# Optimization experiments

Hardware: AMD Instinct MI355X
Metric: run time of the kernel (lower is better)

The kernel has to match this reference:

```python
import jax, jax.numpy as jnp
from jax import lax
import numpy as np

D_MODEL = 1024
BATCH = 16
SEQ = 2048
DEPTH = 1

GRID_W = 64
CTX_LEN = 256
ATT_HEADS = 8
ATT_KV_HEADS = 2
ATT_GROUP = ATT_HEADS // ATT_KV_HEADS
ATT_HEAD_DIM = 64
ATT_WIDTH = ATT_HEADS * ATT_HEAD_DIM
ATT_KV_WIDTH = ATT_KV_HEADS * ATT_HEAD_DIM
WINDOW = 128
BLOCK = 128
ROPE_BASE = 10000.0
HG_WIDTH = D_MODEL // 2
HG_EXPAND = 128
HG_HEADS = HG_WIDTH // HG_EXPAND
CHUNK = 64
D_FF = 2816
N_MOD = 9
IN_WIDTH = ATT_WIDTH + 2 * ATT_KV_WIDTH + 5 * HG_WIDTH + 2 * D_MODEL
EPS = 1e-6
NEG_INF = -1e30


def rmsnorm(x, g):
    x32 = x.astype(jnp.float32)
    y = x32 * lax.rsqrt(jnp.mean(x32 * x32, axis=-1, keepdims=True) + EPS)
    return (y * g.astype(jnp.float32)).astype(x.dtype)


def swiglu(h, w_in, w_out):
    gate, up = jnp.split(h @ w_in, 2, axis=-1)
    return (jax.nn.silu(gate) * up) @ w_out


def ada_pre(z, g, shift, scale):
    return rmsnorm(z, g) * (1 + scale) + shift


def ada_post(z, y, g, gate, w):
    return z + w * gate * rmsnorm(y, g)


def rope_1d(x, pos):
    half = x.shape[-1] // 2
    freqs = ROPE_BASE ** (-jnp.arange(half, dtype=jnp.float32) / half)
    ang = pos.astype(jnp.float32)[:, None] * freqs[None, :]
    cos, sin = jnp.cos(ang).astype(x.dtype), jnp.sin(ang).astype(x.dtype)
    x1, x2 = x[..., :half], x[..., half:]
    return jnp.concatenate([x1 * cos - x2 * sin, x1 * sin + x2 * cos], axis=-1)


def rope_2d(x, row, col):
    h = x.shape[-1] // 2
    return jnp.concatenate([rope_1d(x[..., :h], row), rope_1d(x[..., h:], col)], axis=-1)


def split_in(p):
    sizes = (ATT_WIDTH, ATT_KV_WIDTH, ATT_KV_WIDTH, HG_WIDTH, HG_WIDTH, HG_WIDTH, HG_WIDTH, HG_WIDTH, D_MODEL, D_MODEL)
    points = [int(v) for v in np.cumsum(sizes)[:-1]]
    return jnp.split(p, points, axis=-1)


def q_heads(z):
    B, T, _ = z.shape
    return z.reshape(B, T, ATT_KV_HEADS, ATT_GROUP, ATT_HEAD_DIM).transpose(0, 2, 3, 1, 4)


def kv_heads(z):
    B, T, _ = z.shape
    return z.reshape(B, T, ATT_KV_HEADS, ATT_HEAD_DIM).transpose(0, 2, 1, 3)


def hg_heads(z):
    B, T, _ = z.shape
    return z.reshape(B, T, HG_HEADS, HG_EXPAND).transpose(0, 2, 1, 3)


def hg_merge(o):
    B, H, T, d = o.shape
    return o.transpose(0, 2, 1, 3).reshape(B, T, H * d)


def softmax_with_sink(logits, sink):
    sink_col = jnp.broadcast_to(sink, logits.shape[:-1] + (1,))
    p = jax.nn.softmax(jnp.concatenate([logits, sink_col], axis=-1), axis=-1)
    return p[..., :-1]


def window_attention(q, k, v, kc, vc, sink):
    B, KVH, G, T, hd = q.shape
    nb = T // BLOCK
    scale = hd ** -0.5
    qb = q.reshape(B, KVH, G, nb, BLOCK, hd)

    def band(z):
        zp = jnp.pad(z, ((0, 0), (0, 0), (BLOCK, BLOCK), (0, 0))).reshape(B, KVH, nb + 2, BLOCK, hd)
        return jnp.concatenate([zp[:, :, :nb], zp[:, :, 1:nb + 1], zp[:, :, 2:]], axis=3)

    kb, vb = band(k), band(v)
    blk = jnp.arange(nb)[:, None, None] * BLOCK
    qpos = blk + jnp.arange(BLOCK)[None, :, None]
    kpos = blk - BLOCK + jnp.arange(3 * BLOCK)[None, None, :]
    valid = (jnp.abs(kpos - qpos) <= WINDOW) & (kpos >= 0) & (kpos < T)
    s_band = jnp.einsum('bkgnqd,bknsd->bkgnqs', qb, kb).astype(jnp.float32) * scale
    s_band = jnp.where(valid, s_band, NEG_INF)
    s_ctx = jnp.einsum('bkgnqd,bksd->bkgnqs', qb, kc).astype(jnp.float32) * scale
    sink_b = sink.astype(jnp.float32).reshape(KVH, G)[None, :, :, None, None, None]
    p = softmax_with_sink(jnp.concatenate([s_band, s_ctx], axis=-1), sink_b).astype(v.dtype)
    o = (jnp.einsum('bkgnqs,bknsd->bkgnqd', p[..., :3 * BLOCK], vb)
         + jnp.einsum('bkgnqs,bksd->bkgnqd', p[..., 3 * BLOCK:], vc))
    return o.reshape(B, KVH, G, T, hd).transpose(0, 3, 1, 2, 4).reshape(B, T, KVH * G * hd)


def context_attention(qc, kc, vc, sink):
    B, KVH, G, L, hd = qc.shape
    s = jnp.einsum('bkgqd,bksd->bkgqs', qc, kc).astype(jnp.float32) * (hd ** -0.5)
    sink_b = sink.astype(jnp.float32).reshape(KVH, G)[None, :, :, None, None]
    p = softmax_with_sink(s, sink_b).astype(vc.dtype)
    o = jnp.einsum('bkgqs,bksd->bkgqd', p, vc)
    return o.transpose(0, 3, 1, 2, 4).reshape(B, L, KVH * G * hd)


def gated_scan(q, k, v, logf, s0):
    B, H, T, dk = q.shape
    dv = v.shape[-1]
    n = T // CHUNK

    def chunks(z):
        return jnp.moveaxis(z.reshape(B, H, n, CHUNK, z.shape[-1]), 2, 0)

    tril = jnp.tril(jnp.ones((CHUNK, CHUNK), dtype=bool))

    def step(S, inp):
        qc, kc, vc, lf = inp
        b = jnp.cumsum(lf, axis=-2)
        o_inter = jnp.einsum('bhtd,bhde->bhte', qc * jnp.exp(b), S)
        diff = b[:, :, :, None, :] - b[:, :, None, :, :]
        decay = jnp.where(tril[:, :, None], jnp.exp(jnp.minimum(diff, 0.0)), 0.0)
        scores = jnp.einsum('bhtsd,bhsd->bhts', qc[:, :, :, None, :] * decay, kc)
        o_intra = jnp.einsum('bhts,bhse->bhte', scores, vc)
        b_last = b[:, :, -1:, :]
        k_dec = kc * jnp.exp(b_last - b)
        S_new = jnp.exp(b_last[:, :, 0, :])[..., None] * S + jnp.einsum('bhsd,bhse->bhde', k_dec, vc)
        return S_new, o_inter + o_intra

    S_fin, o = lax.scan(step, s0, (chunks(q), chunks(k), chunks(v), chunks(logf)))
    return jnp.moveaxis(o, 0, 2).reshape(B, H, T, dv), S_fin


def hgrn_bidir(q, v, lf_f, k_f, lf_b, k_b, s0_f, s0_b):
    flip = lambda z: jnp.flip(z, axis=2)
    o_f, s_f = gated_scan(q, k_f, v, lf_f, s0_f)
    o_b, s_b = gated_scan(flip(q), flip(k_b), flip(v), flip(lf_b), s0_b)
    return o_f + flip(o_b), s_f, s_b


def hg_forget(z, lb):
    f = lb + (1.0 - lb) * jax.nn.sigmoid(z.astype(jnp.float32))
    return hg_heads(jnp.log(f)), hg_heads(1.0 - f)


def mixer(h, hc, w_in, sink, lb_f, lb_b, g_hnorm, w_o_attn, w_o_hgrn, w_out, need_ctx):
    B, T, _ = h.shape
    rows = T // GRID_W
    row = jnp.repeat(jnp.arange(rows, dtype=jnp.int32), GRID_W)
    col = jnp.tile(jnp.arange(GRID_W, dtype=jnp.int32), rows)
    f32 = jnp.float32
    aq, ak, av, hq, hff, hfb, hi, hg, ga, gh = split_in(h @ w_in)
    aqc, akc, avc, hqc, hffc, hfbc, hic, hgc, gac, ghc = split_in(hc @ w_in)
    q = rope_2d(q_heads(aq), row, col)
    k = rope_2d(kv_heads(ak), row, col)
    kc, vc = kv_heads(akc), kv_heads(avc)
    o_att = window_attention(q, k, kv_heads(av), kc, vc, sink)
    qhc = hg_heads(jax.nn.silu(hqc.astype(f32)))
    vhc = hg_heads(hic.astype(f32))
    lfc_f, kc_f = hg_forget(hffc, lb_f)
    lfc_b, kc_b = hg_forget(hfbc, lb_b)
    s0 = jnp.zeros((B, HG_HEADS, HG_EXPAND, HG_EXPAND), f32)
    o_hc, s_f, s_b = hgrn_bidir(qhc, vhc, lfc_f, kc_f, lfc_b, kc_b, s0, s0)
    qh = hg_heads(jax.nn.silu(hq.astype(f32)))
    vh = hg_heads(hi.astype(f32))
    lf_f, k_f = hg_forget(hff, lb_f)
    lf_b, k_b = hg_forget(hfb, lb_b)
    o_h, _, _ = hgrn_bidir(qh, vh, lf_f, k_f, lf_b, k_b, s_f, s_b)

    def readout(o, gate):
        return rmsnorm(hg_merge(o), g_hnorm).astype(gate.dtype) * jax.nn.silu(gate)

    def merge(o_a, o_r, g_a, g_r):
        return (jax.nn.sigmoid(g_a) * (o_a @ w_o_attn) + jax.nn.sigmoid(g_r) * (o_r @ w_o_hgrn)) @ w_out

    y = merge(o_att, readout(o_h, hg), ga, gh)
    if not need_ctx:
        return y, None
    o_attc = context_attention(q_heads(aqc), kc, vc, sink)
    yc = merge(o_attc, readout(o_hc, hgc), gac, ghc)
    return y, yc


def setup_inputs(seed: int = 0) -> dict:
    key = jax.random.key(seed)
    ks = jax.random.split(key, 20)
    f32 = jnp.float32

    def nrm(k, shape, scale):
        return jax.random.normal(k, shape, f32) * scale

    D = D_MODEL
    return {
        'x': nrm(ks[0], (BATCH, SEQ, D), 1.0),
        'c': nrm(ks[1], (BATCH, D), 1.0),
        'ctx': nrm(ks[2], (BATCH, CTX_LEN, D), 1.0),
        'c_ctx': nrm(ks[3], (D,), 1.0),
        'w_ada': nrm(ks[4], (DEPTH, D, N_MOD * D), 0.5 * D ** -0.5),
        'b_ada': nrm(ks[5], (DEPTH, N_MOD * D), 0.02),
        'norm_pre': 1.0 + nrm(ks[6], (DEPTH, 3, D), 0.02),
        'norm_post': 1.0 + nrm(ks[7], (DEPTH, 3, D), 0.02),
        'ffn1_w_in': nrm(ks[8], (DEPTH, D, 2 * D_FF), D ** -0.5),
        'ffn1_w_out': nrm(ks[9], (DEPTH, D_FF, D), D_FF ** -0.5),
        'ffn2_w_in': nrm(ks[10], (DEPTH, D, 2 * D_FF), D ** -0.5),
        'ffn2_w_out': nrm(ks[11], (DEPTH, D_FF, D), D_FF ** -0.5),
        'mix_w_in': nrm(ks[12], (DEPTH, D, IN_WIDTH), D ** -0.5),
        'attn_sink': nrm(ks[13], (DEPTH, ATT_HEADS), 0.5),
        'hgrn_lb_fwd': nrm(ks[14], (DEPTH + 1, HG_WIDTH), 0.5),
        'hgrn_lb_bwd': nrm(ks[15], (DEPTH + 1, HG_WIDTH), 0.5),
        'hgrn_norm': 1.0 + nrm(ks[16], (DEPTH, HG_WIDTH), 0.02),
        'w_o_attn': nrm(ks[17], (DEPTH, ATT_WIDTH, D), ATT_WIDTH ** -0.5),
        'w_o_hgrn': nrm(ks[18], (DEPTH, HG_WIDTH, D), HG_WIDTH ** -0.5),
        'w_out': nrm(ks[19], (DEPTH, D, D), D ** -0.5),
    }


def reference(x, c, ctx, c_ctx, w_ada, b_ada, norm_pre, norm_post, ffn1_w_in, ffn1_w_out,
              ffn2_w_in, ffn2_w_out, mix_w_in, attn_sink, hgrn_lb_fwd, hgrn_lb_bwd, hgrn_norm,
              w_o_attn, w_o_hgrn, w_out):
    B, T, D = x.shape
    lb_f_all = jnp.cumsum(jax.nn.softmax(hgrn_lb_fwd.astype(jnp.float32), axis=0), axis=0)
    lb_b_all = jnp.cumsum(jax.nn.softmax(hgrn_lb_bwd.astype(jnp.float32), axis=0), axis=0)
    xc = ctx
    for l in range(DEPTH):
        need_ctx = l < DEPTH - 1
        mod = (jax.nn.silu(c) @ w_ada[l] + b_ada[l]).reshape(B, N_MOD, 1, D)
        mod_c = (jax.nn.silu(c_ctx) @ w_ada[l] + b_ada[l]).reshape(N_MOD, D)
        m = [mod[:, j] for j in range(N_MOD)]
        mc = [mod_c[j] for j in range(N_MOD)]
        h = ada_pre(x, norm_pre[l, 0], m[0], m[1])
        x = ada_post(x, swiglu(h, ffn1_w_in[l], ffn1_w_out[l]), norm_post[l, 0], m[2], 0.5)
        hc = ada_pre(xc, norm_pre[l, 0], mc[0], mc[1])
        xc = ada_post(xc, swiglu(hc, ffn1_w_in[l], ffn1_w_out[l]), norm_post[l, 0], mc[2], 0.5)
        h = ada_pre(x, norm_pre[l, 1], m[3], m[4])
        hc = ada_pre(xc, norm_pre[l, 1], mc[3], mc[4])
        y, yc = mixer(h, hc, mix_w_in[l], attn_sink[l], lb_f_all[l], lb_b_all[l], hgrn_norm[l],
                      w_o_attn[l], w_o_hgrn[l], w_out[l], need_ctx)
        x = ada_post(x, y, norm_post[l, 1], m[5], 1.0)
        h = ada_pre(x, norm_pre[l, 2], m[6], m[7])
        x = ada_post(x, swiglu(h, ffn2_w_in[l], ffn2_w_out[l]), norm_post[l, 2], m[8], 0.5)
        if need_ctx:
            xc = ada_post(xc, yc, norm_post[l, 1], mc[5], 1.0)
            hc = ada_pre(xc, norm_pre[l, 2], mc[6], mc[7])
# ... rest of the reference not shown
```

## Files before the change

### kernel.hip

```cpp
#include <hip/hip_runtime.h>
#include <hip/hip_cooperative_groups.h>
#include <cstdio>
namespace cg = cooperative_groups;

#ifndef MULTI_LAUNCH
#define MULTI_LAUNCH 0
#endif

#ifndef PHASE_MASK
#define PHASE_MASK 0xffff
#endif
#define PH_ON(n) (((PHASE_MASK) >> (n)) & 1)
#define LAS __attribute__((address_space(3)))
typedef unsigned short bf16_t;
typedef short bf16x8 __attribute__((ext_vector_type(8)));
typedef float f32x4 __attribute__((ext_vector_type(4)));
typedef unsigned u32x4 __attribute__((ext_vector_type(4)));
typedef unsigned u32x2 __attribute__((ext_vector_type(2)));

constexpr int D = 1024, NB = 16, T = 2048, L = 256, MLAT = NB * T, MCTX = NB * L, MALL = MLAT + MCTX;
constexpr int DFF = 2816, INW = 5376, NMOD = 9;
constexpr float EPS = 1e-6f;
constexpr int NPH = 16;
constexpr int LDS_BYTES = 139264 + 16;
// ... 378 lines not shown
#define CV_BAR() do { asm volatile("s_waitcnt lgkmcnt(0)" ::: "memory"); __builtin_amdgcn_s_barrier(); asm volatile("" ::: "memory"); } while (0)
    TileDesc cur = tile_desc(p, ws, first, set); f32x4 v0, v1; TILE_LOAD(cur, v0, v1);
    for (int t = first; t < ntiles; t += stride) {
        TileDesc nxt = cur; f32x4 n0 = v0, n1 = v1;
        if (t + stride < ntiles) { nxt = tile_desc(p, ws, t + stride, set); TILE_LOAD(nxt, n0, n1); }
#pragma unroll
        for (int j = 0; j < 4; ++j) { tl[kk * 65 + n4 + j] = v0[j]; tl[(kk + 32) * 65 + n4 + j] = v1[j]; }
        CV_BAR();
        {
            const int ntn = cur.N >> 6, tk = cur.tile / ntn, tn = cur.tile - tk * ntn, k0 = tk * 64, n0c = tn * 64;
            const int n = tid >> 3, ks = tid & 7; float v[8];
#pragma unroll
            for (int j = 0; j < 8; ++j) v[j] = tl[(ks * 8 + j) * 65 + n];
            int col = n0c + n, row = col;
            if (cur.mapmode == 1) { const int bj = col >= DFF ? 1 : 0, rem = col - bj * DFF; row = (rem >> 7) * 256 + bj * 128 + (rem & 127); }
            if (cur.mapmode == 2 && col < 640) { const int i32 = col & 31; row = (col & ~31) + 8 * ((i32 >> 2) & 3) + 4 * (i32 >> 4) + (i32 & 3); }
            u32x4 w; w.x = cvt_pk_bf16(v[0], v[1]); w.y = cvt_pk_bf16(v[2], v[3]); w.z = cvt_pk_bf16(v[4], v[5]); w.w = cvt_pk_bf16(v[6], v[7]);
            *(u32x4*)(cur.Bt + (size_t)row * cur.K + k0 + ks * 8) = w;
        }
        CV_BAR();
        cur = nxt; v0 = n0; v1 = n1;
    }
    __syncthreads();
#undef TILE_LOAD
#undef CV_BAR
}

__device__ __forceinline__ void mod_partial_item(const Params& p, int item, LAS float* sl, int tid) {
    const int ks = item / 18, chunk = item - ks * 18, col = chunk * 512 + tid;
    for (int i = tid; i < 17 * 64; i += 512) { const int b = i >> 6, kk = i & 63; const float cv = b < 16 ? p.c[b * D + ks * 64 + kk] : p.c_ctx[ks * 64 + kk]; sl[i] = siluf_(cv); }
    __syncthreads();
    float acc[17];
#pragma unroll
    for (int b = 0; b < 17; ++b) acc[b] = 0.f;
    const float* w = p.w_ada + (size_t)(ks * 64) * (NMOD * D) + col;
    for (int k0 = 0; k0 < 64; k0 += 16) {
        float wv[16];
#pragma unroll
        for (int j = 0; j < 16; ++j) wv[j] = w[(size_t)(k0 + j) * (NMOD * D)];
#pragma unroll
        for (int j = 0; j < 16; ++j)
#pragma unroll
            for (int b = 0; b < 17; ++b) acc[b] += sl[b * 64 + k0 + j] * wv[j];
    }
    float* part = (float*)(p.ws + OFF_PART);
#pragma unroll
    for (int b = 0; b < 17; ++b) part[(size_t)(ks * 17 + b) * (NMOD * D) + col] = acc[b];
    __syncthreads();
}

__device__ __forceinline__ void row_op(const float* src, const bf16_t* y, float w, const float* gate, const float* gpost, float* xdst,
                                       const float* gpre, const float* shift, const float* scale, bf16_t* hdst, int lane) {
    f32x4 v[4];
#pragma unroll
    for (int i = 0; i < 4; ++i) v[i] = *(const f32x4*)(src + i * 256 + lane * 4);
    if (y) {
        f32x4 yv[4]; float ss = 0.f;
#pragma unroll
        for (int i = 0; i < 4; ++i) { const u32x2 raw = *(const u32x2*)(y + i * 256 + lane * 4); yv[i] = (f32x4){bflo(raw.x), bfhi(raw.x), bflo(raw.y), bfhi(raw.y)};
            ss += yv[i][0] * yv[i][0] + yv[i][1] * yv[i][1] + yv[i][2] * yv[i][2] + yv[i][3] * yv[i][3]; }
        ss = wave_sum(ss);
        const float rstd = rsqrtf(ss * (1.0f / D) + EPS);
#pragma unroll
        for (int i = 0; i < 4; ++i) { const f32x4 g = *(const f32x4*)(gate + i * 256 + lane * 4), gp = *(const f32x4*)(gpost + i * 256 + lane * 4);
            v[i] = v[i] + (w * g) * ((yv[i] * rstd) * gp); }
        if (xdst) {
#pragma unroll
            for (int i = 0; i < 4; ++i) *(f32x4*)(xdst + i * 256 + lane * 4) = v[i];
        }
    }
    if (hdst) {
        float ss = 0.f;
#pragma unroll
        for (int i = 0; i < 4; ++i) ss += v[i][0] * v[i][0] + v[i][1] * v[i][1] + v[i][2] * v[i][2] + v[i][3] * v[i][3];
        ss = wave_sum(ss);
        const float rstd = rsqrtf(ss * (1.0f / D) + EPS);
#pragma unroll
        for (int i = 0; i < 4; ++i) { const f32x4 g = *(const f32x4*)(gpre + i * 256 + lane * 4), sh = *(const f32x4*)(shift + i * 256 + lane * 4), sc = *(const f32x4*)(scale + i * 256 + lane * 4);
            const f32x4 h = ((v[i] * rstd) * g) * (1.0f + sc) + sh;
            u32x2 o; o.x = cvt_pk_bf16(h[0], h[1]); o.y = cvt_pk_bf16(h[2], h[3]);
            *(u32x2*)(hdst + i * 256 + lane * 4) = o; }
    }
}

template <bool HASY, bool HASH, bool SRCBF, int XMODE>
__device__ __forceinline__ void rows_phase(const float* mod, int r0, int r1, const float* srcLat, const float* srcCtx, const bf16_t* srcB, const bf16_t* ybuf, float w, int gate_j,
                                           const float* gpost, void* xdst, const float* gpre, int shift_j, bf16_t* hdst, int lane) {
    f32x4 PA[4], PB[4], PC[4];
    f32x4 cv[4], nv[4]; u32x2 cy[4], ny[4];
    int curb = -1;
#define ROW_LOAD(V, Y, r) do { \
        if (SRCBF) { _Pragma("unroll") for (int i = 0; i < 4; ++i) { const u32x2 raw_ = *(const u32x2*)(srcB + (size_t)(r) * D + i * 256 + lane * 4); V[i] = (f32x4){bflo(raw_.x), bfhi(raw_.x), bflo(raw_.y), bfhi(raw_.y)}; } } \
        else { const float* sp_ = (r) < MLAT ? srcLat + (size_t)(r) * D : srcCtx + (size_t)((r) - MLAT) * D; \
            _Pragma("unroll") for (int i = 0; i < 4; ++i) V[i] = *(const f32x4*)(sp_ + i * 256 + lane * 4); } \
        if (HASY) { _Pragma("unroll") for (int i = 0; i < 4; ++i) Y[i] = *(const u32x2*)(ybuf + (size_t)(r) * D + i * 256 + lane * 4); } } while (0)
    ROW_LOAD(cv, cy, r0);
    f32x4 sxf[4]; u32x2 sxb[4], shb[4]; int rs = -1;
#define ROW_STORE() do { if (rs >= 0) { \
        if (HASY && XMODE == 2) { _Pragma("unroll") for (int i = 0; i < 4; ++i) *(f32x4*)((float*)xdst + (size_t)rs * D + i * 256 + lane * 4) = sxf[i]; } \
        if (HASY && XMODE == 1 && rs < MLAT) { _Pragma("unroll") for (int i = 0; i < 4; ++i) *(u32x2*)((bf16_t*)xdst + (size_t)rs * D + i * 256 + lane * 4) = sxb[i]; } \
        if (HASH) { _Pragma("unroll") for (int i = 0; i < 4; ++i) *(u32x2*)(hdst + (size_t)rs * D + i * 256 + lane * 4) = shb[i]; } } } while (0)
    for (int r = r0; r < r1; ++r) {
        ROW_STORE();
        if (r + 1 < r1) ROW_LOAD(nv, ny, r + 1);
        const int bb = r < MLAT ? (r >> 11) : 16;
        if (bb != curb) {
            curb = bb;
            const float* mr = mod + (size_t)bb * NMOD * D;
#pragma unroll
            for (int i = 0; i < 4; ++i) {
                const int cix = i * 256 + lane * 4;
                if (HASY) PA[i] = (*(const f32x4*)(mr + gate_j * D + cix) * w) * *(const f32x4*)(gpost + cix);
                if (HASH) { PB[i] = *(const f32x4*)(gpre + cix) * (1.0f + *(const f32x4*)(mr + (shift_j + 1) * D + cix)); PC[i] = *(const f32x4*)(mr + shift_j * D + cix); }
            }
        }
        if (HASY) {
            f32x4 yv[4]; float ss = 0.f;
#pragma unroll
            for (int i = 0; i < 4; ++i) { yv[i] = (f32x4){bflo(cy[i].x), bfhi(cy[i].x), bflo(cy[i].y), bfhi(cy[i].y)};
                ss += yv[i][0] * yv[i][0] + yv[i][1] * yv[i][1] + yv[i][2] * yv[i][2] + yv[i][3] * yv[i][3]; }
            ss = wave_sum(ss);
            const float rstd = rsqrtf(ss * (1.0f / D) + EPS);
#pragma unroll
            for (int i = 0; i < 4; ++i) cv[i] = cv[i] + PA[i] * (yv[i] * rstd);
            if (XMODE == 2) {
#pragma unroll
                for (int i = 0; i < 4; ++i) sxf[i] = cv[i];
            }
            if (XMODE == 1) {
#pragma unroll
                for (int i = 0; i < 4; ++i) { u32x2 o; o.x = cvt_pk_bf16(cv[i][0], cv[i][1]); o.y = cvt_pk_bf16(cv[i][2], cv[i][3]); sxb[i] = o;
                    if (r < MLAT) cv[i] = (f32x4){bflo(o.x), bfhi(o.x), bflo(o.y), bfhi(o.y)}; }
            }
        }
        if (HASH) {
            float ss = 0.f;
#pragma unroll
            for (int i = 0; i < 4; ++i) ss += cv[i][0] * cv[i][0] + cv[i][1] * cv[i][1] + cv[i][2] * cv[i][2] + cv[i][3] * cv[i][3];
            ss = wave_sum(ss);
            const float rstd = rsqrtf(ss * (1.0f / D) + EPS);
#pragma unroll
            for (int i = 0; i < 4; ++i) { const f32x4 h = (cv[i] * rstd) * PB[i] + PC[i];
                u32x2 o; o.x = cvt_pk_bf16(h[0], h[1]); o.y = cvt_pk_bf16(h[2], h[3]); shb[i] = o; }
        }
        rs = r;
#pragma unroll
        for (int i = 0; i < 4; ++i) { cv[i] = nv[i]; cy[i] = ny[i]; }
    }
    ROW_STORE();
#undef ROW_STORE
#undef ROW_LOAD
}

__device__ __forceinline__ void attn_item(const Params& p, int item, int wid, int lane) {
    const bf16_t* qbuf = (const bf16_t*)(p.ws + OFF_QBUF);
    const bf16_t* kall = (const bf16_t*)(p.ws + OFF_KALL);
    const bf16_t* vtall = (const bf16_t*)(p.ws + OFF_VT);
    bf16_t* oatt = (bf16_t*)(p.ws + OFF_OATT);
    const int qb = item & 15, kvh = (item >> 4) & 1, b = item >> 5;
    const int g = wid >> 1, qh = wid & 1, head = kvh * 4 + g, q0 = qb * 128 + qh * 64;
    const int fr = lane & 15, fq = lane >> 4;
    const bf16_t* Kp = kall + (size_t)(b * 2 + kvh) * 2304 * 64;
    const bf16_t* Vp = vtall + (size_t)(b * 2 + kvh) * 64 * 2304;
    bf16x8 qf[4][2];
#pragma unroll
    for (int qt = 0; qt < 4; ++qt)
#pragma unroll
        for (int kk = 0; kk < 2; ++kk) qf[qt][kk] = *(const bf16x8*)(qbuf + (size_t)(b * T + q0 + qt * 16 + fr) * 512 + head * 64 + kk * 32 + fq * 8);
    f32x4 o[4][4]; float mrun[4], lrun[4];
#pragma unroll
    for (int qt = 0; qt < 4; ++qt) { mrun[qt] = -1e30f; lrun[qt] = 0.f;
#pragma unroll
        for (int dt = 0; dt < 4; ++dt) o[qt][dt] = (f32x4){0.f, 0.f, 0.f, 0.f}; }
    const int kb_lo = q0 - 128 < 0 ? 0 : q0 - 128, kb_hi = q0 + 192 > T ? T : q0 + 192;
    const int nband = (kb_hi - kb_lo) >> 5;
    for (int it = 0; it < nband + 8; ++it) {
        const bool band = it < nband;
        const int key0 = band ? kb_lo + it * 32 : T + (it - nband) * 32;
        bf16x8 kf[2][2];
#pragma unroll
        for (int kt = 0; kt < 2; ++kt)
#pragma unroll
            for (int kk = 0; kk < 2; ++kk) kf[kt][kk] = *(const bf16x8*)(Kp + (size_t)(key0 + kt * 16 + fr) * 64 + kk * 32 + fq * 8);
        bf16x8 vf[4];
#pragma unroll
        for (int dt = 0; dt < 4; ++dt) {
            const bf16_t* vp = Vp + (size_t)(dt * 16 + fr) * 2304 + key0 + fq * 4;
            const u32x2 lo = *(const u32x2*)vp, hi = *(const u32x2*)(vp + 16);
            u32x4 w; w.x = lo.x; w.y = lo.y; w.z = hi.x; w.w = hi.y;
            vf[dt] = __builtin_bit_cast(bf16x8, w);
        }
        f32x4 sc[4][2];
#pragma unroll
        for (int qt = 0; qt < 4; ++qt) {
            f32x4 s0 = (f32x4){0.f, 0.f, 0.f, 0.f}, s1 = (f32x4){0.f, 0.f, 0.f, 0.f};
            s0 = __builtin_amdgcn_mfma_f32_16x16x32_bf16(kf[0][0], qf[qt][0], s0, 0, 0, 0);
            s0 = __builtin_amdgcn_mfma_f32_16x16x32_bf16(kf[0][1], qf[qt][1], s0, 0, 0, 0);
            s1 = __builtin_amdgcn_mfma_f32_16x16x32_bf16(kf[1][0], qf[qt][0], s1, 0, 0, 0);
            s1 = __builtin_amdgcn_mfma_f32_16x16x32_bf16(kf[1][1], qf[qt][1], s1, 0, 0, 0);
            sc[qt][0] = s0; sc[qt][1] = s1;
        }
        float mx[4];
#pragma unroll
        for (int qt = 0; qt < 4; ++qt)
            mx[qt] = fmaxf(fmaxf(fmaxf(sc[qt][0][0], sc[qt][0][1]), fmaxf(sc[qt][0][2], sc[qt][0][3])), fmaxf(fmaxf(sc[qt][1][0], sc[qt][1][1]), fmaxf(sc[qt][1][2], sc[qt][1][3])));
        const bool needmask = band && (key0 - q0 < -65 || key0 - q0 > 97);
        if (needmask) {
            const int dbase = key0 + fq * 4 - (q0 + fr);
#pragma unroll
            for (int qt = 0; qt < 4; ++qt) {
#pragma unroll
                for (int r = 0; r < 4; ++r) {
                    const int d0 = dbase + r - qt * 16, d1 = d0 + 16;
                    sc[qt][0][r] = (d0 > 128 || d0 < -128) ? -1e30f : sc[qt][0][r];
                    sc[qt][1][r] = (d1 > 128 || d1 < -128) ? -1e30f : sc[qt][1][r];
                }
                mx[qt] = fmaxf(fmaxf(fmaxf(sc[qt][0][0], sc[qt][0][1]), fmaxf(sc[qt][0][2], sc[qt][0][3])), fmaxf(fmaxf(sc[qt][1][0], sc[qt][1][1]), fmaxf(sc[qt][1][2], sc[qt][1][3])));
            }
        }
        float t16[4];
#pragma unroll
        for (int qt = 0; qt < 4; ++qt) t16[qt] = __shfl_xor(mx[qt], 16);
#pragma unroll
        for (int qt = 0; qt < 4; ++qt) mx[qt] = fmaxf(mx[qt], t16[qt]);
#pragma unroll
        for (int qt = 0; qt < 4; ++qt) t16[qt] = __shfl_xor(mx[qt], 32);
        float alpha[4]; bool resc = false;
#pragma unroll
        for (int qt = 0; qt < 4; ++qt) {
            mx[qt] = fmaxf(mx[qt], t16[qt]);
            const float mn = fmaxf(mrun[qt], mx[qt]);
            alpha[qt] = __builtin_amdgcn_exp2f(mrun[qt] - mn);
            resc = resc || (mn != mrun[qt]);
            mrun[qt] = mn;
        }
        bf16x8 pb[4];
#pragma unroll
        for (int qt = 0; qt < 4; ++qt) {
            float pr[8];
#pragma unroll
            for (int r = 0; r < 4; ++r) { pr[r] = __builtin_amdgcn_exp2f(sc[qt][0][r] - mrun[qt]); pr[4 + r] = __builtin_amdgcn_exp2f(sc[qt][1][r] - mrun[qt]); }
            lrun[qt] = lrun[qt] * alpha[qt] + ((pr[0] + pr[1]) + (pr[2] + pr[3])) + ((pr[4] + pr[5]) + (pr[6] + pr[7]));
            u32x4 pw; pw.x = cvt_pk_bf16(pr[0], pr[1]); pw.y = cvt_pk_bf16(pr[2], pr[3]); pw.z = cvt_pk_bf16(pr[4], pr[5]); pw.w = cvt_pk_bf16(pr[6], pr[7]);
            pb[qt] = __builtin_bit_cast(bf16x8, pw);
        }
        if (__any(resc)) {
#pragma unroll
            for (int qt = 0; qt < 4; ++qt)
#pragma unroll
                for (int dt = 0; dt < 4; ++dt) o[qt][dt] *= alpha[qt];
        }
#pragma unroll
        for (int qt = 0; qt < 4; ++qt)
#pragma unroll
            for (int dt = 0; dt < 4; ++dt) o[qt][dt] = __builtin_amdgcn_mfma_f32_16x16x32_bf16(vf[dt], pb[qt], o[qt][dt], 0, 0, 0);
    }
    const float sink = p.attn_sink[head];
#pragma unroll
    for (int qt = 0; qt < 4; ++qt) {
        float lt = lrun[qt]; lt += __shfl_xor(lt, 16); lt += __shfl_xor(lt, 32);
        lt += __builtin_amdgcn_exp2f(sink * 1.44269504f - mrun[qt]);
        const float inv = 1.0f / lt;
        bf16_t* dst = oatt + (size_t)(b * T + q0 + qt * 16 + fr) * 512 + head * 64 + fq * 4;
#pragma unroll
        for (int dt = 0; dt < 4; ++dt) { const f32x4 v = o[qt][dt] * inv; u32x2 w; w.x = cvt_pk_bf16(v[0], v[1]); w.y = cvt_pk_bf16(v[2], v[3]); *(u32x2*)(dst + dt * 16) = w; }
    }
}

constexpr int LQS = 0, LQT = 17408, LKT = 34816, LST = 52224, LKDT = 87040, LVT = 105472, LPP = 123904, LCUM = 133120, LDEC = 135168, LROPE = 131072, LXST = 139264;
__device__ __forceinline__ void hgrn_unit(const Params& p, int unit, LAS unsigned char* lds, int tid) {
    const int dir = unit & 1, h = (unit >> 1) & 3, b = unit >> 3;
    const int wid = tid >> 6, lane = tid & 63, fr = lane & 15, fq = lane >> 4;
    const bf16_t* hbuf = (const bf16_t*)(p.ws + OFF_HBUF);
    bf16_t* odir = (bf16_t*)(p.ws + OFF_ODIR) + (size_t)dir * MLAT * 512;
    LAS bf16_t* Lqs = (LAS bf16_t*)(lds + LQS); LAS bf16_t* Lqt = (LAS bf16_t*)(lds + LQT); LAS bf16_t* Lkt = (LAS bf16_t*)(lds + LKT);
    LAS bf16_t* Lst = (LAS bf16_t*)(lds + LST); LAS bf16_t* Lkdt = (LAS bf16_t*)(lds + LKDT); LAS bf16_t* Lvt = (LAS bf16_t*)(lds + LVT);
    LAS bf16_t* Lp = (LAS bf16_t*)(lds + LPP); LAS float* Lcum = (LAS float*)(lds + LCUM); LAS float* Ldec = (LAS float*)(lds + LDEC);
    const int d = tid & 127, tg = tid >> 7;
    const float* lbraw = dir ? p.lb_bwd : p.lb_fwd;
    const float lbv = 1.0f / (1.0f + __expf(lbraw[512 + h * 128 + d] - lbraw[h * 128 + d]));
    const int colF = (dir ? 1024 : 512) + h * 128 + d, colQ = h * 128 + d, colV = 1536 + h * 128 + d;
    f32x4 Sacc[8];
#pragma unroll
    for (int ei = 0; ei < 8; ++ei) Sacc[ei] = (f32x4){0.f, 0.f, 0.f, 0.f};
#define LDSBAR() do { asm volatile("s_waitcnt lgkmcnt(0)" ::: "memory"); __builtin_amdgcn_s_barrier(); asm volatile("" ::: "memory"); } while (0)
    bf16_t pz[16], pq[16], pv[16];
#define HG_LOAD(cn) do { const bool latn_ = (cn) >= 4; const int ccn_ = latn_ ? (cn) - 4 : (cn); const int rbn_ = latn_ ? b * T : MLAT + b * L; const int sln_ = latn_ ? T - 1 : L - 1; \
        _Pragma("unroll") for (int i = 0; i < 16; ++i) { const int tl_ = ccn_ * 64 + tg * 16 + i, tok_ = dir ? sln_ - tl_ : tl_; const bf16_t* rp_ = hbuf + (size_t)(rbn_ + tok_) * 2048; pz[i] = rp_[colF]; pv[i] = rp_[colV]; if (latn_) pq[i] = rp_[colQ]; } } while (0)
#pragma unroll
    for (int i = 0; i < 16; ++i) pq[i] = 0;
    HG_LOAD(0);
#pragma unroll
    for (int ei = 0; ei < 8; ++ei) { u32x2 z; z.x = 0u; z.y = 0u; *(LAS u32x2*)(Lst + (ei * 16 + fr) * 136 + wid * 16 + fq * 4) = z; }
    LDSBAR();
    for (int c = 0; c < 36; ++c) {
        const bool lat = c >= 4;
        const int cc = lat ? c - 4 : c;
        const int rowbase = lat ? b * T : MLAT + b * L;
        const int seglast = lat ? T - 1 : L - 1;
        float gp[16], kk[16];
#pragma unroll
        for (int i = 0; i < 16; ++i) {
            const float z = bf2f(pz[i]);
            const float f = lbv + (1.0f - lbv) * sigmoidf_(z);
            gp[i] = f; kk[i] = 1.0f - f;
        }
        { float run = gp[15];
#pragma unroll
          for (int i = 14; i >= 0; --i) { kk[i] *= run; run *= gp[i]; } }
#pragma unroll
        for (int i = 1; i < 16; ++i) gp[i] *= gp[i - 1];
        Lcum[tg * 128 + d] = __logf(gp[15]);
        LDSBAR();
        const float c0 = Lcum[d], c1 = Lcum[128 + d], c2 = Lcum[256 + d], c3 = Lcum[384 + d];
        const float off = tg == 0 ? 0.f : tg == 1 ? c0 : tg == 2 ? c0 + c1 : c0 + c1 + c2;
        const float mid = c0 + c1, tot = (c0 + c1) + (c2 + c3);
        const float e_off = __expf(off), e_om = __expf(off - mid), e_mo = __expf(mid - off), e_to = __expf(tot - off);
        const float rgl = __builtin_amdgcn_rcpf(gp[15]);
#define rg kk
#pragma unroll
        for (int i = 0; i < 16; ++i) kk[i] *= rgl;
        if (lat) {
#pragma unroll
            for (int i = 0; i < 16; ++i) {
                const int t = tg * 16 + i;
                const float qg = bf2f(pq[i]) * gp[i];
                Lqs[t * 136 + d] = f2bf(qg * e_off);
                Lqt[t * 136 + d] = f2bf(qg * e_om);
                Lkt[t * 136 + d] = f2bf(rg[i] * e_mo);
            }
        }
        {
            u32x4 w0, w1;
            w0.x = cvt_pk_bf16(rg[0] * e_to, rg[1] * e_to); w0.y = cvt_pk_bf16(rg[2] * e_to, rg[3] * e_to); w0.z = cvt_pk_bf16(rg[4] * e_to, rg[5] * e_to); w0.w = cvt_pk_bf16(rg[6] * e_to, rg[7] * e_to);
            w1.x = cvt_pk_bf16(rg[8] * e_to, rg[9] * e_to); w1.y = cvt_pk_bf16(rg[10] * e_to, rg[11] * e_to); w1.z = cvt_pk_bf16(rg[12] * e_to, rg[13] * e_to); w1.w = cvt_pk_bf16(rg[14] * e_to, rg[15] * e_to);
            *(LAS u32x4*)(Lkdt + d * 72 + tg * 16) = w0; *(LAS u32x4*)(Lkdt + d * 72 + tg * 16 + 8) = w1;
            if (tg == 0) Ldec[d] = __expf(tot);
        }
        {
            u32x4 w0, w1;
            w0.x = pv[0] | ((unsigned)pv[1] << 16); w0.y = pv[2] | ((unsigned)pv[3] << 16); w0.z = pv[4] | ((unsigned)pv[5] << 16); w0.w = pv[6] | ((unsigned)pv[7] << 16);
            w1.x = pv[8] | ((unsigned)pv[9] << 16); w1.y = pv[10] | ((unsigned)pv[11] << 16); w1.z = pv[12] | ((unsigned)pv[13] << 16); w1.w = pv[14] | ((unsigned)pv[15] << 16);
            *(LAS u32x4*)(Lvt + d * 72 + tg * 16) = w0; *(LAS u32x4*)(Lvt + d * 72 + tg * 16 + 8) = w1;
        }
        if (c + 1 < 36) HG_LOAD(c + 1);
        LDSBAR();
        if (lat) {
            const int ti = wid >> 1;
#pragma unroll
            for (int uu = 0; uu < 2; ++uu) {
                const int si = (wid & 1) * 2 + uu;
                f32x4 a = (f32x4){0.f, 0.f, 0.f, 0.f};
#pragma unroll
                for (int k4 = 0; k4 < 4; ++k4) {
                    const bf16x8 af = *(const LAS bf16x8*)(Lqt + (ti * 16 + fr) * 136 + k4 * 32 + fq * 8);
                    const bf16x8 bf = *(const LAS bf16x8*)(Lkt + (si * 16 + fr) * 136 + k4 * 32 + fq * 8);
                    a = __builtin_amdgcn_mfma_f32_16x16x32_bf16(af, bf, a, 0, 0, 0);
                }
                const int s = si * 16 + fr;
#pragma unroll
                for (int r = 0; r < 4; ++r) { const int t = ti * 16 + fq * 4 + r; const float v = (si <= ti && s <= t) ? a[r] : 0.f; Lp[t * 72 + s] = f2bf(v); }
            }
            LDSBAR();
#pragma unroll
            for (int uu = 0; uu < 4; ++uu) {
                const int ei = (wid & 1) * 4 + uu;
                f32x4 a = (f32x4){0.f, 0.f, 0.f, 0.f};
#pragma unroll
                for (int k4 = 0; k4 < 4; ++k4) {
                    const bf16x8 af = *(const LAS bf16x8*)(Lqs + (ti * 16 + fr) * 136 + k4 * 32 + fq * 8);
                    const bf16x8 bf = *(const LAS bf16x8*)(Lst + (ei * 16 + fr) * 136 + k4 * 32 + fq * 8);
                    a = __builtin_amdgcn_mfma_f32_16x16x32_bf16(af, bf, a, 0, 0, 0);
                }
#pragma unroll
                for (int k2 = 0; k2 < 2; ++k2) {
                    const bf16x8 af = *(const LAS bf16x8*)(Lp + (ti * 16 + fr) * 72 + k2 * 32 + fq * 8);
                    const bf16x8 bf = *(const LAS bf16x8*)(Lvt + (ei * 16 + fr) * 72 + k2 * 32 + fq * 8);
                    a = __builtin_amdgcn_mfma_f32_16x16x32_bf16(af, bf, a, 0, 0, 0);
                }
#pragma unroll
                for (int r = 0; r < 4; ++r) {
                    const int tl = cc * 64 + ti * 16 + fq * 4 + r, tok = dir ? seglast - tl : tl;
                    odir[(size_t)(rowbase + tok) * 512 + h * 128 + ei * 16 + fr] = f2bf(a[r]);
                }
            }
        }
        {
            const f32x4 dec = *(const LAS f32x4*)(Ldec + wid * 16 + fq * 4);
#pragma unroll
            for (int ei = 0; ei < 8; ++ei) {
                f32x4 a = Sacc[ei] * dec;
#pragma unroll
                for (int k2 = 0; k2 < 2; ++k2) {
                    const bf16x8 af = *(const LAS bf16x8*)(Lkdt + (wid * 16 + fr) * 72 + k2 * 32 + fq * 8);
                    const bf16x8 bf = *(const LAS bf16x8*)(Lvt + (ei * 16 + fr) * 72 + k2 * 32 + fq * 8);
                    a = __builtin_amdgcn_mfma_f32_16x16x32_bf16(af, bf, a, 0, 0, 0);
                }
                Sacc[ei] = a;
            }
        }
        LDSBAR();
#pragma unroll
        for (int ei = 0; ei < 8; ++ei) { u32x2 w; w.x = cvt_pk_bf16(Sacc[ei][0], Sacc[ei][1]); w.y = cvt_pk_bf16(Sacc[ei][2], Sacc[ei][3]);
            *(LAS u32x2*)(Lst + (ei * 16 + fr) * 136 + wid * 16 + fq * 4) = w; }
    }
    __syncthreads();
#undef HG_LOAD
#undef rg
}

#define XB_TMO      128
#define XB_XCNT(j)  (256  + 64 * (j))
#define XB_XSUB(j)  (1280 + 64 * (j))
#define XB_XGEN(j)  (2304 + 64 * (j))
#define XB_TOP      3328
#define XB_TOPGEN   3392
#define XCD_BAR_WORDS 3456
#define XB_SPIN_CAP (1u << 20)
__device__ __forceinline__ unsigned xb_ld(unsigned* p)              { return __hip_atomic_load(p, __ATOMIC_RELAXED, __HIP_MEMORY_SCOPE_AGENT); }
__device__ __forceinline__ unsigned xb_add(unsigned* p, unsigned v) { return __hip_atomic_fetch_add(p, v, __ATOMIC_RELAXED, __HIP_MEMORY_SCOPE_AGENT); }
__device__ __forceinline__ unsigned xb_xcc_id() { return (unsigned)__builtin_amdgcn_s_getreg((3 << 11) | 20) & 0xFu; }
#define XB_SPIN(cond, bar) do { unsigned _sp = 0; while (cond) { __builtin_amdgcn_s_sleep(1); \
    if ((++_sp & 255u) == 0u) { if (xb_ld(&(bar)[XB_TMO])) break; if (_sp > XB_SPIN_CAP) { atomicAdd(&(bar)[XB_TMO], 1u); break; } } } } while (0)
__device__ __forceinline__ void xcd_barrier_complete(unsigned* bar, unsigned x, unsigned& nloc, unsigned& nx) {
    const unsigned G = gridDim.x * gridDim.y * gridDim.z;
    unsigned sum, cnt, mine, sp = 0u;
    for (;;) {
        sum = 0u; cnt = 0u; mine = 0u;
#pragma unroll
        for (unsigned j = 0; j < 16; ++j) { const unsigned c = xb_ld(&bar[XB_XCNT(j)]); sum += c; cnt += (c > 0u) ? 1u : 0u; mine = (j == x) ? c : mine; }
        if (sum == G) break;
        __builtin_amdgcn_s_sleep(1);
        if ((++sp & 255u) == 0u) { if (xb_ld(&bar[XB_TMO])) break; if (sp > XB_SPIN_CAP) { atomicAdd(&bar[XB_TMO], 1u); break; } }
    }
    nloc = mine > 0u ? mine : 1u; nx = cnt > 0u ? cnt : 1u;
}
__device__ __forceinline__ void xcd_barrier(unsigned* bar, volatile LAS unsigned* st) {
    asm volatile("s_waitcnt vmcnt(0)" ::: "memory");
    __syncthreads();
    if (threadIdx.x == 0) {
        const unsigned x = xb_xcc_id();
        __builtin_amdgcn_s_waitcnt(0);
        unsigned nloc = st[0], nx = st[1];
        if (nloc == 0u) { xcd_barrier_complete(bar, x, nloc, nx); st[0] = nloc; st[1] = nx; }
        const unsigned old = xb_add(&bar[XB_XSUB(x)], 1u);
        const unsigned gen = old / nloc;
        if (old + 1u == (gen + 1u) * nloc) {
            __builtin_amdgcn_fence(__ATOMIC_RELEASE, "agent");
            asm volatile("s_waitcnt vmcnt(0)" ::: "memory");
            const unsigned og = xb_add(&bar[XB_TOP], 1u);
            const unsigned tg = og / nx;
            if (og + 1u == (tg + 1u) * nx) xb_add(&bar[XB_TOPGEN], 1u);
            else XB_SPIN(xb_ld(&bar[XB_TOPGEN]) == tg, bar);
            __builtin_amdgcn_fence(__ATOMIC_ACQUIRE, "agent");
            xb_add(&bar[XB_XGEN(x)], 1u);
            asm volatile("s_waitcnt vmcnt(0)" ::: "memory");
        } else {
            XB_SPIN(xb_ld(&bar[XB_XGEN(x)]) == gen, bar);
            __builtin_amdgcn_fence(__ATOMIC_ACQUIRE, "agent");
            asm volatile("s_waitcnt vmcnt(0)" ::: "memory");
        }
    }
    __syncthreads();
}

__global__ void __launch_bounds__(512, 2) mega(Params p, int ph_lo, int ph_hi) {
    extern __shared__ __attribute__((aligned(16))) unsigned char shm[];
    LAS unsigned char* lds = (LAS unsigned char*)shm;
    volatile LAS unsigned* xst = (volatile LAS unsigned*)(lds + LXST);
    unsigned* xbar = (unsigned*)(p.ws + OFF_BAR);
    if (threadIdx.x == 0) { xst[0] = 0u; xst[1] = 0u; }
    __syncthreads();
    if (ph_hi - ph_lo > 1 && threadIdx.x == 0) (void)xb_add(&xbar[XB_XCNT(xb_xcc_id())], 1u);
#ifndef PROBE_PH
#define PROBE_PH -1
#define PROBE_EXTRA 0
#endif
    for (int phi = ph_lo; phi < ph_hi + PROBE_EXTRA; ++phi) {
        const int ph = (PROBE_PH < 0 || phi <= PROBE_PH) ? phi : (phi <= PROBE_PH + PROBE_EXTRA ? PROBE_PH : phi - PROBE_EXTRA);
        int tid = threadIdx.x; asm volatile("" : "+v"(tid));
        int G = gridDim.x, c = blockIdx.x; asm volatile("" : "+s"(G), "+s"(c));
        unsigned char* ws = p.ws;
        const int wid = tid >> 6, lane = tid & 63;
        const float* mod = (const float*)(ws + OFF_MOD);
        switch (ph) {
        case 0: if (PH_ON(0)) {
            for (int it = c; it < 288 + 1; it += G) {
                if (it < 288) mod_partial_item(p, it, (LAS float*)lds, tid);
                else { for (int i = tid; i < 1024; i += 512) { const int pos = i >> 4, fi = i & 15; const float fr_ = powf(10000.0f, -(float)fi / 16.0f), ang = (float)pos * fr_;
                        ((float2*)(ws + OFF_ROPE))[i] = make_float2(cosf(ang), sinf(ang)); } }
            }
            __syncthreads();
            convert_tiles(p, ws, 0, 3968, c, G, (LAS float*)lds, tid);
        } break;
        case 1: if (PH_ON(1)) {
            const float* part = (const float*)(ws + OFF_PART);
            for (int i = c * 512 + tid; i < 17 * NMOD * D; i += G * 512) {
                const int n = i % (NMOD * D);
                float s = p.b_ada[n];
#pragma unroll
                for (int ks = 0; ks < 16; ++ks) s += part[(size_t)ks * 17 * NMOD * D + i];
                ((float*)(ws + OFF_MOD))[i] = s;
            }
        } break;
        case 2: if (PH_ON(2)) {
            const int gw = c * 8 + wid, rpw = MALL / (G * 8);
            rows_phase<false, true, false, 0>(mod, gw * rpw, gw * rpw + rpw, p.x, p.ctx, (const bf16_t*)p.out, (const bf16_t*)(ws + OFF_Y), 0.f, 0, p.norm_post, p.out, p.norm_pre, 0, (bf16_t*)(ws + OFF_HA), lane);
        } break;
        case 3: case 13: if (PH_ON(3)) {
            const bool second = ph == 13;
            RectOrder S; S.A = (const char*)(ws + OFF_HA); S.B = (const char*)(ws + OFF_WFFN_IN); S.K = D; S.nM = second ? 128 : 144; S.nN = 22; S.nwg = S.nM * S.nN; S.G = G; S.c = c; S.pm0 = 0;
            EpiSwiglu E; E.act = (bf16_t*)(ws + OFF_ACT);
            gemm_phase(lds, D, S, E, tid);
        } break;
        case 4: case 5: case 11: case 14: if (PH_ON(4)) {
            RectOrder S; S.G = G; S.c = c; S.nN = 4; S.pm0 = 0; int K; bool dogemm = true;
            if (ph == 11) { S.A = (const char*)(ws + OFF_U); S.B = (const char*)(ws + OFF_WOUT); K = D; S.nM = 128; }
            else { S.A = (const char*)(ws + OFF_ACT); S.B = (const char*)(ws + OFF_WFFN_OUT); K = DFF; S.nM = 128; }
            if (ph == 5) {
                if (c >= 64) {
                    dogemm = false;
                    const int nw = (G - 64) * 8, gw = (c - 64) * 8 + wid, rpw = (MLAT + nw - 1) / nw;
                    const int r0 = gw * rpw, r1 = r0 + rpw < MLAT ? r0 + rpw : MLAT;
                    if (r0 < MLAT) rows_phase<true, true, false, 1>(mod, r0, r1, p.x, p.ctx, (const bf16_t*)p.out, (const bf16_t*)(ws + OFF_Y), 0.5f, 2, p.norm_post, p.out, p.norm_pre + D, 3, (bf16_t*)(ws + OFF_HA), lane);
                } else { S.nM = 16; S.pm0 = 128; S.G = 64; }
            }
            S.K = K; S.nwg = S.nM * S.nN;
            if (dogemm) {
                EpiBf16 E; E.C = (bf16_t*)(ws + OFF_Y); E.ldc = D;
                gemm_phase(lds, K, S, E, tid);
            }
        } break;
        case 6: if (PH_ON(5)) {
            const int gw = c * 8 + wid, rpw = MCTX / (G * 8);
            rows_phase<true, true, false, 0>(mod, MLAT + gw * rpw, MLAT + gw * rpw + rpw, p.x, p.ctx, (const bf16_t*)p.out, (const bf16_t*)(ws + OFF_Y), 0.5f, 2, p.norm_post, p.out, p.norm_pre + D, 3, (bf16_t*)(ws + OFF_HA), lane);
        } break;
        case 7: if (PH_ON(6)) {
            MixOrder S; S.A = (const char*)(ws + OFF_HA); S.B = (const char*)(ws + OFF_WMIX); S.G = G; S.c = c;
            EpiMixIn E; E.qbuf = (bf16_t*)(ws + OFF_QBUF); E.kall = (bf16_t*)(ws + OFF_KALL); E.vt = (bf16_t*)(ws + OFF_VT); E.hbuf = (bf16_t*)(ws + OFF_HBUF); E.gbuf = (bf16_t*)(ws + OFF_GBUF);
            ((LAS f32x4*)(lds + 131072))[tid] = ((const f32x4*)(ws + OFF_ROPE))[tid];
            __syncthreads();
            E.rope = (const LAS float2*)(lds + 131072);
            gemm_phase(lds, D, S, E, tid);
        } break;
        case 8: if (PH_ON(7)) {
            const int half = G >> 1;
#ifndef REP_HGRN
#define REP_HGRN 1
#define REP_ATTN 1
#endif
            if (c < half) { for (int rep = 0; rep < REP_HGRN; ++rep) for (int it = c; it < 128; it += half) hgrn_unit(p, it, lds, tid);
                convert_tiles(p, ws, 1, 2112, c, half, (LAS float*)lds, tid); }
            else { int tid2 = tid; asm volatile("" : "+v"(tid2));
                for (int rep = 0; rep < REP_ATTN; ++rep) for (int it = c - half; it < 512; it += G - half) attn_item(p, it, tid2 >> 6, tid2 & 63);
            }
        } break;
        case 9: if (PH_ON(8)) {
            const bf16_t* of = (const bf16_t*)(ws + OFF_ODIR); const bf16_t* ob = of + (size_t)MLAT * 512;
            const bf16_t* gb = (const bf16_t*)(ws + OFF_GBUF); bf16_t* orr = (bf16_t*)(ws + OFF_OR);
            for (int r = c * 8 + wid; r < MLAT; r += G * 8) {
                const u32x4 a = *(const u32x4*)(of + (size_t)r * 512 + lane * 8), bq = *(const u32x4*)(ob + (size_t)r * 512 + lane * 8);
                const u32x4 gq = *(const u32x4*)(gb + (size_t)r * 2560 + lane * 8);
                float v[8]; float ss = 0.f;
#pragma unroll
                for (int q = 0; q < 4; ++q) { v[q * 2] = bflo(a[q]) + bflo(bq[q]); v[q * 2 + 1] = bfhi(a[q]) + bfhi(bq[q]); ss += v[q * 2] * v[q * 2] + v[q * 2 + 1] * v[q * 2 + 1]; }
                ss = wave_sum(ss);
                const float rstd = rsqrtf(ss * (1.0f / 512.0f) + EPS);
                const f32x4 g0 = *(const f32x4*)(p.hgrn_norm + lane * 8), g1 = *(const f32x4*)(p.hgrn_norm + lane * 8 + 4);
                float o[8];
#pragma unroll
                for (int q = 0; q < 4; ++q) {
                    const float h0 = bflo(gq[q]), h1 = bfhi(gq[q]);
                    const float gg0 = q < 2 ? g0[q * 2] : g1[q * 2 - 4], gg1 = q < 2 ? g0[q * 2 + 1] : g1[q * 2 - 3];
                    o[q * 2] = v[q * 2] * rstd * gg0 * siluf_(h0); o[q * 2 + 1] = v[q * 2 + 1] * rstd * gg1 * siluf_(h1);
                }
                u32x4 w; w.x = cvt_pk_bf16(o[0], o[1]); w.y = cvt_pk_bf16(o[2], o[3]); w.z = cvt_pk_bf16(o[4], o[5]); w.w = cvt_pk_bf16(o[6], o[7]);
                *(u32x4*)(orr + (size_t)r * 512 + lane * 8) = w;
            }
            __syncthreads();
        } break;
        case 10: if (PH_ON(9)) {
            MergeOrder S; S.A0 = (const char*)(ws + OFF_OATT); S.B0 = (const char*)(ws + OFF_WOA); S.A1 = (const char*)(ws + OFF_OR); S.B1 = (const char*)(ws + OFF_WOH); S.G = G; S.c = c;
            EpiMerge E; E.gbuf = (const bf16_t*)(ws + OFF_GBUF); E.U = (bf16_t*)(ws + OFF_U);
            gemm_phase(lds, 512, S, E, tid);
        } break;
        case 12: if (PH_ON(11)) {
            const int gw = c * 8 + wid, rpw = MLAT / (G * 8);
            rows_phase<true, true, true, 1>(mod, gw * rpw, gw * rpw + rpw, p.x, p.ctx, (const bf16_t*)p.out, (const bf16_t*)(ws + OFF_Y), 1.0f, 5, p.norm_post + D, ws + OFF_X2, p.norm_pre + 2 * D, 6, (bf16_t*)(ws + OFF_HA), lane);
        } break;
        case 15: if (PH_ON(14)) {
            const int gw = c * 8 + wid, rpw = MLAT / (G * 8);
            rows_phase<true, false, true, 2>(mod, gw * rpw, gw * rpw + rpw, p.x, p.ctx, (const bf16_t*)(ws + OFF_X2), (const bf16_t*)(ws + OFF_Y), 0.5f, 8, p.norm_post + 2 * D, p.out, p.norm_pre, 0, (bf16_t*)(ws + OFF_HA), lane);
        } break;
        default: break;
        }
        if (phi + 1 < ph_hi + PROBE_EXTRA) xcd_barrier(xbar, xst);
    }
}

extern "C" void kernel_launch(void* const* d_in, const int* in_sizes, int n_in, void* d_out, int out_size, void* d_ws, size_t ws_size, hipStream_t stream) {
    static int grid_blocks = 0;
    if (!grid_blocks) {
        hipFuncSetAttribute((const void*)mega, hipFuncAttributeMaxDynamicSharedMemorySize, LDS_BYTES);
        int dev = 0, cus = 0, per_cu = 0;
        hipGetDevice(&dev);
        hipDeviceGetAttribute(&cus, hipDeviceAttributeMultiprocessorCount, dev);
        hipOccupancyMaxActiveBlocksPerMultiprocessor(&per_cu, mega, 512, LDS_BYTES);
        if (per_cu < 1) per_cu = 1;
        if (per_cu > 1) per_cu = 1;
        grid_blocks = cus * per_cu;
        if (grid_blocks > 256) grid_blocks = 256;
    }
    Params p{};
    const float** pp = (const float**)&p;
    for (int i = 0; i < 20; ++i) pp[i] = (const float*)d_in[i];
    p.out = (float*)d_out; p.ws = (unsigned char*)d_ws;
    hipMemsetAsync((unsigned char*)d_ws + OFF_BAR, 0, XCD_BAR_WORDS * sizeof(unsigned), stream);
#if MULTI_LAUNCH
    for (int ph = 0; ph < NPH; ++ph) { hipLaunchKernelGGL(mega, dim3(grid_blocks), dim3(512), LDS_BYTES, stream, p, ph, ph + 1); }
#else
    hipLaunchKernelGGL(mega, dim3(grid_blocks), dim3(512), LDS_BYTES, stream, p, 0, NPH);
#endif
}
```

Baseline: 2.184 ms.

## Stage attention K/V tiles through LDS with a multi-stage async pipeline

The attention work item now has all eight waves cooperatively load K and transposed-V tiles for the block's union key window into LDS, using global_load_lds with a 4-stage ring and XOR swizzle. Waves then read their fragments from LDS instead of each issuing redundant global loads, and skip tiles outside their own window. This is meant to cut duplicated global/L2 traffic and hide load latency behind the MFMA work. In exchange it adds a block-wide barrier every iteration and forces waves with different windows to step through the same tile sequence in lockstep.

```diff
diff --git a/kernel.hip b/kernel.hip
--- a/kernel.hip
+++ b/kernel.hip
@@ -554,16 +554,29 @@
 #undef ROW_LOAD
 }
 
-__device__ __forceinline__ void attn_item(const Params& p, int item, int wid, int lane) {
+constexpr int AT_NS = 4, AT_STAGE = 8192;
+__device__ __forceinline__ void attn_item(const Params& p, int item, int tid, LAS unsigned char* lds) {
     const bf16_t* qbuf = (const bf16_t*)(p.ws + OFF_QBUF);
     const bf16_t* kall = (const bf16_t*)(p.ws + OFF_KALL);
     const bf16_t* vtall = (const bf16_t*)(p.ws + OFF_VT);
     bf16_t* oatt = (bf16_t*)(p.ws + OFF_OATT);
+    const int wid = __builtin_amdgcn_readfirstlane(tid >> 6), lane = tid & 63;
     const int qb = item & 15, kvh = (item >> 4) & 1, b = item >> 5;
     const int g = wid >> 1, qh = wid & 1, head = kvh * 4 + g, q0 = qb * 128 + qh * 64;
     const int fr = lane & 15, fq = lane >> 4;
     const bf16_t* Kp = kall + (size_t)(b * 2 + kvh) * 2304 * 64;
     const bf16_t* Vp = vtall + (size_t)(b * 2 + kvh) * 64 * 2304;
+    const int blo = qb * 128 - 128 < 0 ? 0 : qb * 128 - 128, bhi = qb * 128 + 256 > T ? T : qb * 128 + 256;
+    const int nbb = (bhi - blo) >> 5, ntile = nbb + 8;
+    const int wlo = q0 - 128 < 0 ? 0 : q0 - 128, whi = q0 + 192 > T ? T : q0 + 192;
+    const char* src; int tile_step;
+    if (wid < 4) { const int key = tid >> 3, pc = tid & 7, ch = pc ^ (key & 7); src = (const char*)(Kp + (size_t)key * 64 + ch * 8); tile_step = 32 * 64 * 2; }
+    else { const int j = tid - 256, row = j >> 2, pc = j & 3, ch = pc ^ ((row >> 2) & 3); src = (const char*)(Vp + (size_t)row * 2304 + ch * 8); tile_step = 32 * 2; }
+    const unsigned ldsw = (unsigned)wid * 1024u;
+#define AT_ISSUE(t) do { const int tt_ = (t) < ntile ? (t) : ntile - 1; const int k0_ = tt_ < nbb ? blo + tt_ * 32 : T + (tt_ - nbb) * 32; \
+        __builtin_amdgcn_global_load_lds((const unsigned*)(src + (size_t)(k0_ >> 5) * tile_step), (LAS unsigned*)(lds + ((t) & (AT_NS - 1)) * AT_STAGE + ldsw), 16, 0, 0); } while (0)
+    asm volatile("s_waitcnt lgkmcnt(0)" ::: "memory"); __builtin_amdgcn_s_barrier(); asm volatile("" ::: "memory");
+    AT_ISSUE(0); AT_ISSUE(1); AT_ISSUE(2);
     bf16x8 qf[4][2];
 #pragma unroll
     for (int qt = 0; qt < 4; ++qt)
@@ -574,21 +587,26 @@
     for (int qt = 0; qt < 4; ++qt) { mrun[qt] = -1e30f; lrun[qt] = 0.f;
 #pragma unroll
         for (int dt = 0; dt < 4; ++dt) o[qt][dt] = (f32x4){0.f, 0.f, 0.f, 0.f}; }
-    const int kb_lo = q0 - 128 < 0 ? 0 : q0 - 128, kb_hi = q0 + 192 > T ? T : q0 + 192;
-    const int nband = (kb_hi - kb_lo) >> 5;
-    for (int it = 0; it < nband + 8; ++it) {
-        const bool band = it < nband;
-        const int key0 = band ? kb_lo + it * 32 : T + (it - nband) * 32;
+    asm volatile("s_waitcnt vmcnt(0)" ::: "memory");
+    for (int it = 0; it < ntile; ++it) {
+        if (it > 0) asm volatile("s_waitcnt vmcnt(2)" ::: "memory");
+        __builtin_amdgcn_s_barrier(); asm volatile("" ::: "memory");
+        AT_ISSUE(it + 3);
+        const bool band = it < nbb;
+        const int key0 = band ? blo + it * 32 : T + (it - nbb) * 32;
+        if (band && (key0 < wlo || key0 >= whi)) continue;
+        const LAS unsigned char* st = lds + (it & (AT_NS - 1)) * AT_STAGE;
         bf16x8 kf[2][2];
 #pragma unroll
         for (int kt = 0; kt < 2; ++kt)
 #pragma unroll
-            for (int kk = 0; kk < 2; ++kk) kf[kt][kk] = *(const bf16x8*)(Kp + (size_t)(key0 + kt * 16 + fr) * 64 + kk * 32 + fq * 8);
+            for (int kk = 0; kk < 2; ++kk) { const int key = kt * 16 + fr, ch = kk * 4 + fq; kf[kt][kk] = *(const LAS bf16x8*)(st + key * 128 + ((ch ^ (key & 7)) << 4)); }
         bf16x8 vf[4];
 #pragma unroll
         for (int dt = 0; dt < 4; ++dt) {
-            const bf16_t* vp = Vp + (size_t)(dt * 16 + fr) * 2304 + key0 + fq * 4;
-            const u32x2 lo = *(const u32x2*)vp, hi = *(const u32x2*)(vp + 16);
+            const int row = dt * 16 + fr, sw = (row >> 2) & 3;
+            const u32x2 lo = *(const LAS u32x2*)(st + 4096 + row * 64 + (((fq >> 1) ^ sw) << 4) + (fq & 1) * 8);
+            const u32x2 hi = *(const LAS u32x2*)(st + 4096 + row * 64 + (((2 + (fq >> 1)) ^ sw) << 4) + (fq & 1) * 8);
             u32x4 w; w.x = lo.x; w.y = lo.y; w.z = hi.x; w.w = hi.y;
             vf[dt] = __builtin_bit_cast(bf16x8, w);
         }
@@ -657,6 +675,7 @@
 #pragma unroll
             for (int dt = 0; dt < 4; ++dt) o[qt][dt] = __builtin_amdgcn_mfma_f32_16x16x32_bf16(vf[dt], pb[qt], o[qt][dt], 0, 0, 0);
     }
+#undef AT_ISSUE
     const float sink = p.attn_sink[head];
 #pragma unroll
     for (int qt = 0; qt < 4; ++qt) {
@@ -665,8 +684,10 @@
         const float inv = 1.0f / lt;
         bf16_t* dst = oatt + (size_t)(b * T + q0 + qt * 16 + fr) * 512 + head * 64 + fq * 4;
 #pragma unroll
-        for (int dt = 0; dt < 4; ++dt) { const f32x4 v = o[qt][dt] * inv; u32x2 w; w.x = cvt_pk_bf16(v[0], v[1]); w.y = cvt_pk_bf16(v[2], v[3]); *(u32x2*)(dst + dt * 16) = w; }
-    }
+        for (int dt = 0; dt < 4; ++dt) { const f32x4 v = o[qt][dt] * inv; u32x2 w; w.x = cvt_pk_bf16(v[0], v[1]); w.y = cvt_pk_bf16(v[2], v[3]);
+            *(u32x2*)(dst + dt * 16) = w; }
+    }
+    asm volatile("s_waitcnt vmcnt(0)" ::: "memory");
 }
 
 constexpr int LQS = 0, LQT = 17408, LKT = 34816, LST = 52224, LKDT = 87040, LVT = 105472, LPP = 123904, LCUM = 133120, LDEC = 135168, LROPE = 131072, LXST = 139264;
@@ -954,7 +975,7 @@
             if (c < half) { for (int rep = 0; rep < REP_HGRN; ++rep) for (int it = c; it < 128; it += half) hgrn_unit(p, it, lds, tid);
                 convert_tiles(p, ws, 1, 2112, c, half, (LAS float*)lds, tid); }
             else { int tid2 = tid; asm volatile("" : "+v"(tid2));
-                for (int rep = 0; rep < REP_ATTN; ++rep) for (int it = c - half; it < 512; it += G - half) attn_item(p, it, tid2 >> 6, tid2 & 63);
+                for (int rep = 0; rep < REP_ATTN; ++rep) for (int it = c - half; it < 512; it += G - half) attn_item(p, it, tid2, lds);
             }
         } break;
         case 9: if (PH_ON(8)) {
```

New measurement: 2.146 ms. About the same (-1.8%).
